# Optimization experiments

Measured on AMD Instinct MI355X. Metric: run time of the kernel, lower is better.

The kernel has to match this reference:

```python
import math
import jax
import jax.numpy as jnp
from jax import lax

D_MODEL = 2048
BATCH = 2
SEQ = 16384
DEPTH = 4
DEC_BATCH = 8
DEC_SEQ = 64
PAST_LEN = 1024

CHUNK = 64
Q_BLOCK = 128
N_SEGMENTS = 16
A_HEADS = 4
A_NOPE = 128
A_ROPE = 64
A_VDIM = 128
Q_LORA = 512
KV_LORA = 512
ROPE_THETA = 10000.0
B_HEADS = 4
B_DIM = 128
B_PREV_CHUNKS = 8
B_PAST = B_PREV_CHUNKS * CHUNK
B_REL_CLIP = 128
C_HEADS = 4
C_DIM = 128
HEAD_DIM_OUT = 128
N_OUT_HEADS = A_HEADS + B_HEADS + C_HEADS
MIX_WIDTH = N_OUT_HEADS * HEAD_DIM_OUT
D_FF = 5632
CONV_W = 3
EPS = 1e-6

B_WIDTH = B_HEADS * B_DIM
C_WIDTH = C_HEADS * C_DIM
IN_WIDTH = Q_LORA + KV_LORA + A_ROPE + 3 * B_WIDTH + 3 * C_WIDTH
IN_SPLITS = [Q_LORA, Q_LORA + KV_LORA, Q_LORA + KV_LORA + A_ROPE, Q_LORA + KV_LORA + A_ROPE + 3 * B_WIDTH]
A_SCALE = 1.0 / math.sqrt(A_NOPE + A_ROPE)
B_SCALE = 1.0 / math.sqrt(B_DIM)
C_SCALE = 1.0 / math.sqrt(C_DIM)


def rmsnorm(x, g):
    xf = x.astype(jnp.float32)
    y = xf * lax.rsqrt(jnp.mean(xf * xf, axis=-1, keepdims=True) + EPS)
    return (y * g.astype(jnp.float32)).astype(x.dtype)


def rope(x, pos):
    half = x.shape[-1] // 2
    inv = ROPE_THETA ** (-jnp.arange(half, dtype=jnp.float32) / half)
    ang = pos.astype(jnp.float32)[:, None] * inv[None, :]
    ang = ang.reshape(ang.shape[:1] + (1,) * (x.ndim - 3) + (half,))
    cos, sin = jnp.cos(ang), jnp.sin(ang)
    xf = x.astype(jnp.float32)
    x1, x2 = xf[..., :half], xf[..., half:]
    return jnp.concatenate([x1 * cos - x2 * sin, x1 * sin + x2 * cos], axis=-1).astype(x.dtype)


def key_positions(pos, n_past):
    past = pos[0] - n_past + jnp.arange(n_past, dtype=jnp.int32)
    return jnp.concatenate([past, pos])


def sweep_queries(attend, q_parts, q_pos, n_past):
    n_q = q_pos.shape[0]
    if n_q <= Q_BLOCK:
        return attend(q_parts, q_pos, n_past + n_q)
    nb = n_q // Q_BLOCK
    n_seg = min(N_SEGMENTS, nb)
    bounds = [(i * nb) // n_seg for i in range(n_seg + 1)]
    outs = []
    for b0, b1 in zip(bounds[:-1], bounds[1:]):
        nblk = b1 - b0
        lo, hi = b0 * Q_BLOCK, b1 * Q_BLOCK
        blocks = tuple(jnp.moveaxis(t[:, lo:hi].reshape((t.shape[0], nblk, Q_BLOCK) + t.shape[2:]), 1, 0)
                       for t in q_parts)
        out = lax.map(lambda a, e=n_past + hi: attend(a[0], a[1], e),
                      (blocks, q_pos[lo:hi].reshape(nblk, Q_BLOCK)))
        out = jnp.moveaxis(out, 0, 1)
        outs.append(out.reshape((out.shape[0], nblk * Q_BLOCK) + out.shape[3:]))
    return jnp.concatenate(outs, axis=1)


def mla_attend(q, q_pos, k, v, k_pos):
    s = jnp.einsum('bqhd,bkhd->bhqk', q, k).astype(jnp.float32) * A_SCALE
    mask = (k_pos[None, :] // CHUNK) <= (q_pos[:, None] // CHUNK)
    s = jnp.where(mask, s, -jnp.inf)
    e = jnp.exp(s - jnp.max(s, axis=-1, keepdims=True))
    denom = jnp.transpose(jnp.sum(e, axis=-1), (0, 2, 1))[..., None]
    o = jnp.einsum('bhqk,bkhd->bqhd', e.astype(v.dtype), v)
    return (o.astype(jnp.float32) / denom).astype(v.dtype)


def band_attend(q, k, v, q_pos, k_pos, valid, rel_bias):
    s = jnp.einsum('bnqhd,bnkhd->bnhqk', q, k).astype(jnp.float32) * B_SCALE
    rel = jnp.clip(q_pos[:, None] - k_pos[None, :], -B_REL_CLIP, B_REL_CLIP) + B_REL_CLIP
    s = s + rel_bias[:, rel].astype(jnp.float32)[None, None]
    qc, kc = q_pos // CHUNK, k_pos // CHUNK
    band = (kc[None, :] <= qc[:, None]) & (kc[None, :] >= qc[:, None] - B_PREV_CHUNKS)
    mask = band[None, None, None] & valid[None, :, None, None, :]
    p = jax.nn.softmax(jnp.where(mask, s, -jnp.inf), axis=-1)
    return jnp.einsum('bnhqk,bnkhd->bnqhd', p.astype(v.dtype), v)


def band_prompt(q, k, v, rel_bias):
    n_b, n_t, n_h, d = q.shape
    nc = n_t // CHUNK
    idx = jnp.arange(nc)[:, None] + jnp.arange(B_PREV_CHUNKS + 1)[None, :]

    def gather_band(t):
        tc = jnp.pad(t.reshape(n_b, nc, CHUNK, n_h, d), ((0, 0), (B_PREV_CHUNKS, 0), (0, 0), (0, 0), (0, 0)))
        return tc[:, idx].reshape(n_b, nc, (B_PREV_CHUNKS + 1) * CHUNK, n_h, d)

    q_pos = B_PAST + jnp.arange(CHUNK, dtype=jnp.int32)
    k_pos = jnp.arange((B_PREV_CHUNKS + 1) * CHUNK, dtype=jnp.int32)
    valid = jnp.repeat(idx >= B_PREV_CHUNKS, CHUNK, axis=1)
    out = band_attend(q.reshape(n_b, nc, CHUNK, n_h, d), gather_band(k), gather_band(v), q_pos, k_pos, valid, rel_bias)
    return out.reshape(n_b, n_t, n_h, d)


def band_sample(q, k, v, k_past, v_past, pos, rel_bias):
    k_pos = key_positions(pos, k_past.shape[1])
    k_all = jnp.concatenate([k_past, k], axis=1)[:, None]
    v_all = jnp.concatenate([v_past, v], axis=1)[:, None]
    valid = (k_pos >= 0)[None]
    return band_attend(q[:, None], k_all, v_all, pos, k_pos, valid, rel_bias)[:, 0]


def rev_cumsum_keys(L):
    n_k = L.shape[-1]
    pad = (-n_k) % Q_BLOCK
    Lp = jnp.pad(L, [(0, 0)] * (L.ndim - 1) + [(0, pad)])
    nk = Lp.shape[-1] // Q_BLOCK
    Lb = Lp.reshape(L.shape[:-1] + (nk, Q_BLOCK))
    ar = jnp.arange(Q_BLOCK)
    tri = (ar[None, :] >= ar[:, None]).astype(L.dtype)
    within = jnp.einsum('...nj,sj->...ns', Lb, tri, precision=lax.Precision.HIGHEST)
    an = jnp.arange(nk)
    tri_n = (an[None, :] > an[:, None]).astype(L.dtype)
    after = jnp.einsum('...n,mn->...m', jnp.sum(Lb, axis=-1), tri_n, precision=lax.Precision.HIGHEST)
    return (within + after[..., None]).reshape(Lp.shape)[..., :n_k]


def sb_attend(q, q_pos, k, v, k_pos):
    z = jnp.einsum('bqhd,bkhd->bhqk', q, k).astype(jnp.float32) * C_SCALE
    causal = k_pos[None, :] < q_pos[:, None]
    log_keep = jnp.where(causal, jax.nn.log_sigmoid(-z), 0.0)
    log_w = z + rev_cumsum_keys(log_keep)
    w = jnp.exp(jnp.where(causal, log_w, -jnp.inf))
    return jnp.einsum('bhqk,bkhd->bqhd', w.astype(v.dtype), v)


def conv_ffn(h, conv_past, w_up, w_conv, b_conv, w_down):
    n_t = h.shape[1]
    u = jnp.concatenate([conv_past, h @ w_up], axis=1)
    c = b_conv
    for i in range(CONV_W):
        c = c + w_conv[i] * u[:, i:i + n_t]
    a, g = jnp.split(c, 2, axis=-1)
    y = (jax.nn.silu(a) * g) @ w_down
    return y, u[:, u.shape[1] - (CONV_W - 1):]


def layer(x, pos, ckv_past, kr_past, bk_past, bv_past, ck_past, cv_past, conv_past,
          g_attn, w_in, g_q, w_uq, g_kv, w_uk, w_uv, rel_bias, g_heads, w_out,
          g_ffn, w_up, w_conv, b_conv, w_down, prompt):
    n_b, n_t, _ = x.shape
    h = rmsnorm(x, g_attn)
    cq, ckv_raw, kr_raw, qkv_b, qkv_c = jnp.split(h @ w_in, IN_SPLITS, axis=-1)

    q_a = (rmsnorm(cq, g_q) @ w_uq).reshape(n_b, n_t, A_HEADS, A_NOPE + A_ROPE)
    q_a = jnp.concatenate([q_a[..., :A_NOPE], rope(q_a[..., A_NOPE:], pos)], axis=-1)
    ckv = rmsnorm(ckv_raw, g_kv)
    krope = rope(kr_raw, pos)
    ckv_all = jnp.concatenate([ckv_past, ckv], axis=1)
    kr_all = jnp.concatenate([kr_past, krope], axis=1)
    n_past = ckv_past.shape[1]
    n_k = ckv_all.shape[1]
    ka_pos = key_positions(pos, n_past)
    k_a = jnp.concatenate([(ckv_all @ w_uk).reshape(n_b, n_k, A_HEADS, A_NOPE),
                           jnp.broadcast_to(kr_all[:, :, None], (n_b, n_k, A_HEADS, A_ROPE))], axis=-1)
    v_a = (ckv_all @ w_uv).reshape(n_b, n_k, A_HEADS, A_VDIM)
    out_a = sweep_queries(lambda qs, qp, e: mla_attend(qs[0], qp, k_a[:, :e], v_a[:, :e], ka_pos[:e]),
                          (q_a,), pos, n_past)

    qkv_b = qkv_b.reshape(n_b, n_t, 3, B_HEADS, B_DIM)
    q_b, k_b, v_b = qkv_b[:, :, 0], qkv_b[:, :, 1], qkv_b[:, :, 2]
    if prompt:
        out_b = band_prompt(q_b, k_b, v_b, rel_bias)
        rows = min(B_PAST, n_t)
        bk_new, bv_new = k_b[:, n_t - rows:], v_b[:, n_t - rows:]
    else:
        out_b = band_sample(q_b, k_b, v_b, bk_past, bv_past, pos, rel_bias)
        bk_new, bv_new = k_b, v_b

    qkv_c = qkv_c.reshape(n_b, n_t, 3, C_HEADS, C_DIM)
    q_c, k_c, v_c = qkv_c[:, :, 0], qkv_c[:, :, 1], qkv_c[:, :, 2]
    k_c_all = jnp.concatenate([ck_past, k_c], axis=1)
    v_c_all = jnp.concatenate([cv_past, v_c], axis=1)
    nc_past = ck_past.shape[1]
    kc_pos = key_positions(pos, nc_past)
    out_c = sweep_queries(lambda qs, qp, e: sb_attend(qs[0], qp, k_c_all[:, :e], v_c_all[:, :e], kc_pos[:e]),
                          (q_c,), pos, nc_past)

    heads = jnp.concatenate([out_a, out_b, out_c], axis=2)
    mixed = rmsnorm(heads, g_heads.reshape(N_OUT_HEADS, HEAD_DIM_OUT)).reshape(n_b, n_t, MIX_WIDTH)
    x = x + mixed @ w_out
    y, conv_new = conv_ffn(rmsnorm(x, g_ffn), conv_past, w_up, w_conv, b_conv, w_down)
    x = x + y
    return x, ckv, krope, bk_new, bv_new, k_c, v_c, conv_new


def setup_inputs(seed: int = 0) -> dict:
    key = jax.random.key(seed)
    ks = jax.random.split(key, 32)
    f32 = jnp.float32

    def nrm(k, shape, scale=1.0):
        return scale * jax.random.normal(k, shape, f32)

    def gain(k, shape):
        return 1.0 + 0.02 * jax.random.normal(k, shape, f32)

    r_b = min(B_PAST, PAST_LEN)
    return {
        'x_prompt': nrm(ks[0], (BATCH, SEQ, D_MODEL)),
        'x_sample': nrm(ks[1], (DEC_BATCH, DEC_SEQ, D_MODEL)),
        'cache_a_ckv': nrm(ks[2], (DEPTH, DEC_BATCH, PAST_LEN, KV_LORA)),
        'cache_a_krope': nrm(ks[3], (DEPTH, DEC_BATCH, PAST_LEN, A_ROPE)),
        'cache_b_k': nrm(ks[4], (DEPTH, DEC_BATCH, r_b, B_HEADS, B_DIM)),
        'cache_b_v': nrm(ks[5], (DEPTH, DEC_BATCH, r_b, B_HEADS, B_DIM)),
        'cache_c_k': nrm(ks[6], (DEPTH, DEC_BATCH, PAST_LEN, C_HEADS, C_DIM)),
        'cache_c_v': nrm(ks[7], (DEPTH, DEC_BATCH, PAST_LEN, C_HEADS, C_DIM)),
        'state_conv': nrm(ks[8], (DEPTH, DEC_BATCH, CONV_W - 1, 2 * D_FF)),
        'g_attn': gain(ks[9], (DEPTH, D_MODEL)),
        'w_in': nrm(ks[10], (DEPTH, D_MODEL, IN_WIDTH), D_MODEL ** -0.5),
        'g_q': gain(ks[11], (DEPTH, Q_LORA)),
        'w_uq': nrm(ks[12], (DEPTH, Q_LORA, A_HEADS * (A_NOPE + A_ROPE)), Q_LORA ** -0.5),
        'g_kv': gain(ks[13], (DEPTH, KV_LORA)),
        'w_uk': nrm(ks[14], (DEPTH, KV_LORA, A_HEADS * A_NOPE), KV_LORA ** -0.5),
# ... rest of the reference not shown
```

## Files before the change

kernel.hip:

```cpp
#include <hip/hip_runtime.h>
#include <cstdio>
#include <cstdint>

#define LAS __attribute__((address_space(3)))
#define GAS __attribute__((address_space(1)))
typedef unsigned short bf16_t;
typedef short bf16x8 __attribute__((ext_vector_type(8)));
typedef short s16x4 __attribute__((ext_vector_type(4)));
typedef float f32x2 __attribute__((ext_vector_type(2)));
typedef float f32x4 __attribute__((ext_vector_type(4)));
typedef float f32x16 __attribute__((ext_vector_type(16)));
typedef unsigned u32x2 __attribute__((ext_vector_type(2)));
typedef unsigned u32x4 __attribute__((ext_vector_type(4)));
typedef __bf16 bf16x2_t __attribute__((ext_vector_type(2)));

constexpr int DM = 2048, NB = 2, SEQ = 16384, DEPTH = 4, SB = 8, SS = 64, PAST = 1024;
constexpr int MP = NB * SEQ, MS = SB * SS, MT = MP + MS;
constexpr int CSTR = PAST + SS, BSTR = 512 + SS;
constexpr int MC = MP + SB * CSTR, MBB = MP + SB * BSTR;
constexpr int NIN = 4352, DFF = 5632, NUP = 2 * DFF, NMIX = 1536;
constexpr float EPS = 1e-6f;
constexpr float LOG2E = 1.4426950408889634f;
constexpr float SC_A = 0.07216878364870322f * LOG2E;
constexpr float SC_BC = 0.08838834764831845f * LOG2E;
// ... 18 lines not shown
constexpr size_t WS_HG = WS_WDN + (size_t)DM * DFF * 2;
constexpr size_t WS_H = WS_HG + 16384;
constexpr size_t WS_ATT = AL(WS_H + (size_t)(MT + 512) * DM * 2);
constexpr size_t WS_CQ = WS_ATT;
constexpr size_t WS_QA = WS_CQ + (size_t)MT * 512 * 2;
constexpr size_t WS_CKV = WS_QA + (size_t)MT * 768 * 2;
constexpr size_t WS_KR = WS_CKV + (size_t)MC * 512 * 2;
constexpr size_t WS_KA = WS_KR + (size_t)MC * 64 * 2;
constexpr size_t WS_VA = WS_KA + (size_t)MC * 512 * 2;
constexpr size_t WS_QB = WS_VA + (size_t)MC * 512 * 2;
constexpr size_t WS_KB = WS_QB + (size_t)MT * 512 * 2;
constexpr size_t WS_VB = WS_KB + (size_t)MBB * 512 * 2;
constexpr size_t WS_QC = WS_VB + (size_t)MBB * 512 * 2;
constexpr size_t WS_KC = WS_QC + (size_t)MT * 512 * 2;
constexpr size_t WS_VC = WS_KC + (size_t)MC * 512 * 2;
constexpr size_t WS_HEADS = WS_VC + (size_t)MC * 512 * 2;
constexpr size_t WS_ATT_END = WS_HEADS + (size_t)MT * NMIX * 2;
constexpr size_t WS_ACT = WS_ATT;
constexpr size_t WS_PART = AL((WS_ATT_END > WS_ACT + (size_t)MT * DFF * 2 ? WS_ATT_END : WS_ACT + (size_t)MT * DFF * 2) + 65536);
constexpr int NS_DOWN = 11, NS_OUT = 6;
constexpr size_t WS_SSQ = AL(WS_PART + (size_t)NS_DOWN * MS * DM * 4);
constexpr size_t SSQ_BYTES = (size_t)(DEPTH + 1) * 2 * MT * 4;
constexpr size_t WS_SSP = AL(WS_SSQ + SSQ_BYTES);
constexpr size_t WS_END = AL(WS_SSP + (size_t)MT * 32 * 4) + 65536;
static_assert(WS_END < (size_t)1000 * 1000 * 1000, "workspace map");

constexpr int CW_BAR = 4096;
constexpr int CW_Q = 16384;
constexpr int CW_KMAX = 65536;
constexpr int KMAXL_OFF = 131072 + 2048;
constexpr int XCH_OFF = 131072 + 4096;

constexpr int RING_BYTES = 131072, MISC_OFF = RING_BYTES + 320, LDS_BYTES = 147456;

__device__ __forceinline__ unsigned cvtpk(float lo, float hi) { f32x2 v = {lo, hi}; bf16x2_t b = __builtin_convertvector(v, bf16x2_t); return __builtin_bit_cast(unsigned, b); }
__device__ __forceinline__ float bf_lo(unsigned u) { return __uint_as_float(u << 16); }
__device__ __forceinline__ float bf_hi(unsigned u) { return __uint_as_float(u & 0xffff0000u); }
__device__ __forceinline__ float wave_sum(float v) {
#pragma unroll
    for (int o = 1; o < 64; o <<= 1) v += __shfl_xor(v, o);
    return v;
}
#define LDS_WAIT() asm volatile("s_waitcnt lgkmcnt(0)" ::: "memory")
#define VM_WAIT() asm volatile("s_waitcnt vmcnt(0)" ::: "memory")
__device__ __forceinline__ int fresh_tid() { int t = threadIdx.x; asm volatile("" : "+v"(t)); return t; }
namespace pg8 {
constexpr int BM = 256, BK = 64, HALF = 128, HTB = HALF * BK * 2, STAGE_BYTES = 8 * HTB, NXCD = 8, WGM = 4;
// ... 378 lines not shown
            const unsigned tg = og / nx;
            if (og + 1u == (tg + 1u) * nx) xb_add(&bar[XB_TOPGEN], 1u);
            else XB_SPIN(xb_ld(&bar[XB_TOPGEN]) == tg, bar);
            __builtin_amdgcn_fence(__ATOMIC_ACQUIRE, "agent");
            xb_add(&bar[XB_XGEN(b.x)], 1u);
            asm volatile("s_waitcnt vmcnt(0)" ::: "memory");
        } else {
            XB_SPIN(xb_ld(&bar[XB_XGEN(b.x)]) == gen, bar);
            __builtin_amdgcn_fence(__ATOMIC_ACQUIRE, "agent");
            asm volatile("s_waitcnt vmcnt(0)" ::: "memory");
        }
    }
    __syncthreads();
}

struct MapIn  { __device__ __forceinline__ int operator()(int c) const { if (c < 1024) return c; if (c < 1088) { const int i = c - 1024; return 4096 + 2 * (i & 31) + (i >> 5); } return c - 64; } };
struct MapUq  { __device__ __forceinline__ int operator()(int c) const { const int hd = c / 192, j = c - hd * 192; if (j < 128) return c; const int i = j - 128; return hd * 192 + 128 + 2 * (i & 31) + (i >> 5); } };
struct MapOff { int off; __device__ __forceinline__ int operator()(int c) const { return c + off; } };
struct MapUp  { __device__ __forceinline__ int operator()(int c) const { if (c < DFF) return 256 * (c >> 7) + (c & 127); const int d = c - DFF; return 256 * (d >> 7) + 128 + (d & 127); } };

template <class MAP>
__device__ __forceinline__ void transpose_item(const float* W, int K, int N, bf16_t* WT, LAS float* scr, int item, int lane, MAP map, const float* gk = nullptr) {
    const int nblk = N / 32, kb = item / nblk, nb = item - kb * nblk, k0 = 64 * kb, n0 = 32 * nb;
#pragma unroll 8
    for (int i = 0; i < 32; ++i) { const int kk = 2 * i + (lane >> 5); scr[kk * 33 + (lane & 31)] = __builtin_nontemporal_load(W + (size_t)(k0 + kk) * N + n0 + (lane & 31)); }
    LDS_WAIT(); asm volatile("" ::: "memory");
    const int c = lane & 7;
    f32x4 g0 = {1.f, 1.f, 1.f, 1.f}, g1 = g0;
    if (gk) { g0 = *(const f32x4*)(gk + k0 + 8 * c); g1 = *(const f32x4*)(gk + k0 + 8 * c + 4); }
#pragma unroll
    for (int j = 0; j < 4; ++j) { const int n = (lane >> 3) + 8 * j; const LAS float* s = scr + (8 * c) * 33 + n;
        u32x4 o; o.x = cvtpk(s[0 * 33] * g0[0], s[1 * 33] * g0[1]); o.y = cvtpk(s[2 * 33] * g0[2], s[3 * 33] * g0[3]); o.z = cvtpk(s[4 * 33] * g1[0], s[5 * 33] * g1[1]); o.w = cvtpk(s[6 * 33] * g1[2], s[7 * 33] * g1[3]);
        *(u32x4*)(WT + (size_t)map(n0 + n) * K + k0 + 8 * c) = o; }
    LDS_WAIT(); asm volatile("" ::: "memory");
}

__device__ __forceinline__ void prep_row_f32(const float* xrow, bf16_t* orow, float* ssq, int lane) {
    const f32x4* xr = (const f32x4*)xrow + lane;
    f32x4 v[8]; float s = 0.f;
#pragma unroll
    for (int j = 0; j < 8; ++j) v[j] = __builtin_nontemporal_load(xr + 64 * j);
#pragma unroll
    for (int j = 0; j < 8; ++j) s += (v[j][0] * v[j][0] + v[j][1] * v[j][1]) + (v[j][2] * v[j][2] + v[j][3] * v[j][3]);
    s = wave_sum(s);
    if (lane == 0) *ssq = s;
    u32x2* o8 = (u32x2*)orow + lane;
#pragma unroll
    for (int j = 0; j < 8; ++j) { u32x2 w; w.x = cvtpk(v[j][0], v[j][1]); w.y = cvtpk(v[j][2], v[j][3]); o8[64 * j] = w; }
// ... 96 lines not shown
typedef short v4i16_t __attribute__((ext_vector_type(4)));
#ifndef SM_THR
#define SM_THR 8.0f
#endif
constexpr int IMG_K = 0, IMG_V = 16384, IMG_R = 32768, SLOT_BYTES = 40960, NSLOT = 3;
constexpr int OFF_BIAS = NSLOT * SLOT_BYTES, OFF_SLOT = OFF_BIAS + 1040, OFF_DONE = OFF_SLOT + 16, STAGE_ROWB = 272, STAGE_WAVE = 32 * STAGE_ROWB;
static_assert(8 * STAGE_WAVE <= OFF_BIAS && OFF_DONE + 32 <= RING_BYTES, "attention LDS map");
struct Tens { const bf16_t* Q; int qpitch; const bf16_t* K; const bf16_t* KR; const bf16_t* V; bf16_t* HEADS; const float* gh; const float* bias; };
__device__ __forceinline__ s16x4 vtr(const LAS unsigned char* p) { return __builtin_bit_cast(s16x4, __builtin_amdgcn_ds_read_tr16_b64_v4i16((LAS v4i16_t*)p)); }
#define ATT_MFMA(a, b, c) __builtin_amdgcn_mfma_f32_32x32x16_bf16((a), (b), (c), 0, 0, 0)
#define ATT_BAR() do { asm volatile("s_waitcnt lgkmcnt(0)" ::: "memory"); __builtin_amdgcn_s_barrier(); asm volatile("" ::: "memory"); } while (0)

template <int VAR>
__device__ __forceinline__ void attn_unit(LAS unsigned char* lds, const Tens& T, int head, int qrow0, int nw, int krow0, int qrel0, float kmax2) {
    constexpr int DQK = VAR == 0 ? 192 : 128, KS = DQK / 16;
    const int tid = fresh_tid(), w = __builtin_amdgcn_readfirstlane(tid >> 6), lane = tid & 63, r = lane & 31, h = lane >> 5;
    const bool active = w < nw;
    const int qw = qrel0 + 32 * w;
    int t_lo = 0, t_hi;
    if (VAR == 0) t_hi = (qrel0 + 32 * (nw - 1)) >> 6;
    else if (VAR == 1) { t_lo = (qrel0 >> 6) - 8; if (t_lo < 0) t_lo = 0; t_hi = (qrel0 + 32 * (nw - 1)) >> 6; }
    else t_hi = (qrel0 + 32 * (nw - 1) + 30) >> 6;
    const int nt = t_hi - t_lo + 1;
    unsigned oK[2];
#pragma unroll
    for (int i = 0; i < 2; ++i) { const int p = 64 * (w + 8 * i) + lane, row = p >> 4, pos = p & 15, ch = pos ^ (((row & 3) << 2) | ((row >> 2) & 3));
        oK[i] = (unsigned)(((krow0 + row) * 512 + 128 * head + 8 * ch) * 2); }
    unsigned oR = 0;
    if (VAR == 0) { const int p = 64 * w + lane, row = p >> 3, pos = p & 7, ch = pos ^ ((row >> 1) & 7); oR = (unsigned)(((krow0 + row) * 64 + 8 * ch) * 2); }
    const char* gKb = (const char*)T.K; const char* gVb = (const char*)T.V; const char* gRb = (const char*)T.KR;
#define ATT_DMA(kt_, slot_) do { LAS unsigned char* sb_ = lds + (slot_) * SLOT_BYTES + w * 1024; \
        _Pragma("unroll") for (int i_ = 0; i_ < 2; ++i_) { \
            __builtin_amdgcn_global_load_lds((const unsigned*)(gKb + (size_t)(kt_) * 65536 + oK[i_]), (LAS unsigned*)(sb_ + IMG_K + i_ * 8192), 16, 0, 0); \
            __builtin_amdgcn_global_load_lds((const unsigned*)(gVb + (size_t)(kt_) * 65536 + oK[i_]), (LAS unsigned*)(sb_ + IMG_V + i_ * 8192), 16, 0, 0); } \
        if (VAR == 0) __builtin_amdgcn_global_load_lds((const unsigned*)(gRb + (size_t)(kt_) * 8192 + oR), (LAS unsigned*)(sb_ + IMG_R), 16, 0, 0); } while (0)
#define ATT_WAIT_TILE(more_) do { if (more_) { if (VAR == 0) asm volatile("s_waitcnt vmcnt(5)" ::: "memory"); else asm volatile("s_waitcnt vmcnt(4)" ::: "memory"); } else asm volatile("s_waitcnt vmcnt(0)" ::: "memory"); } while (0)
#define ATT_TILE(i_) ((VAR == 2) ? (t_hi - (i_)) : (t_lo + (i_)))
    ATT_DMA(ATT_TILE(0), 0); if (nt > 1) ATT_DMA(ATT_TILE(1), 1);
    bf16x8 qf[KS];
    { const bf16_t* qp = T.Q + (size_t)(qrow0 + 32 * (active ? w : 0) + r) * T.qpitch + head * DQK + 8 * h;
#pragma unroll
      for (int ds = 0; ds < KS; ++ds) qf[ds] = *(const bf16x8*)(qp + 16 * ds); }
    if (VAR == 1) { LAS float* bl = (LAS float*)(lds + OFF_BIAS); if (tid < 257) bl[tid] = T.bias[tid] * LOG2E; }
    volatile LAS int* doneit = (volatile LAS int*)(lds + OFF_DONE);
    float zb = 0.f;
    if (VAR == 2) {
        if (tid < 8) doneit[tid] = (tid < nw) ? 0x7fffffff : -1;
        float qs = 0.f;
#pragma unroll
        for (int ds = 0; ds < KS; ++ds)
#pragma unroll
            for (int e = 0; e < 8; ++e) { const float qv = __uint_as_float(((unsigned)(unsigned short)qf[ds][e]) << 16); qs += qv * qv; }
        qs += __shfl_xor(qs, 32);
        zb = sqrtf(qs * kmax2) * 1.02f + 1.0f;
    }
    bool wdone = false;
    asm volatile("s_waitcnt vmcnt(0)" ::: "memory");
    ATT_BAR();
    f32x16 o[4];
#pragma unroll
    for (int d = 0; d < 4; ++d)
#pragma unroll
        for (int i = 0; i < 16; ++i) o[d][i] = 0.f;
    float m_run = 0.f, l_run = 0.f, carry = 0.f; bool first = true;
    const int i16 = lane & 15, q4 = i16 >> 2, p4 = i16 & 3, blk = (lane >> 4) & 1;
    const int swl = ((r & 3) << 2) | ((r >> 2) & 3);
    const int krow = IMG_K + 256 * r, rrow = IMG_R + 128 * r, rsw = (r >> 1) & 7;
    const int vlow = 2 * blk + (p4 >> 1);
    const int vb0 = IMG_V + 256 * (4 * h + q4) + 16 * (vlow ^ (h & 3)) + 8 * (p4 & 1);
    const int vb1 = IMG_V + 256 * (4 * h + q4 + 8) + 16 * (vlow ^ ((h + 2) & 3)) + 8 * (p4 & 1);
    u32x4 pk[4];
#define ATT_PV(sl_) do { const LAS unsigned char* vs_ = (sl_); \
        _Pragma("unroll") for (int ks_ = 0; ks_ < 4; ++ks_) { const bf16x8 pf_ = __builtin_bit_cast(bf16x8, pk[ks_]); \
            _Pragma("unroll") for (int db_ = 0; db_ < 4; ++db_) { const int dx_ = ((db_ ^ q4) << 6) + 4096 * ks_; \
                const s16x4 lo_ = vtr(vs_ + vb0 + dx_), hi_ = vtr(vs_ + vb1 + dx_); const bf16x8 vf_ = __builtin_shufflevector(lo_, hi_, 0, 1, 2, 3, 4, 5, 6, 7); o[db_] = ATT_MFMA(vf_, pf_, o[db_]); } \
            asm volatile("" ::: "memory"); } } while (0)
    int slot = 0;
    for (int it = 0; it < nt; ++it) {
        if (VAR == 2 && it > 0) { int c = 0;
#pragma unroll
            for (int j = 0; j < 8; ++j) c += (doneit[j] < it) ? 1 : 0;
// ... 164 lines not shown
#define PHASE_MASK 0xFFFF
#endif
#ifndef WGM_RES
#define WGM_RES 4
#endif
#ifndef DUP_A
#define DUP_A 0
#endif
#ifndef DUP_UP
#define DUP_UP 0
#endif
#ifndef DUP_IN
#define DUP_IN 0
#endif
#ifndef DUP_W
#define DUP_W 0
#endif
#ifndef DUP_BC
#define DUP_BC 0
#endif
#ifndef DUP_N2
#define DUP_N2 0
#endif
struct Args { const float* in[25]; float* out; unsigned char* ws; };

constexpr int PTAB_OFF = RING_BYTES + 1024;
__device__ __forceinline__ const void* ldptr(volatile LAS unsigned long long* t_, int k) {
    unsigned tb = (unsigned)(size_t)t_; asm volatile("" : "+s"(tb));
    volatile LAS unsigned long long* t = (volatile LAS unsigned long long*)(size_t)tb;
    const unsigned long long v = t[k];
    const unsigned lo = (unsigned)__builtin_amdgcn_readfirstlane((int)(unsigned)v), hi = (unsigned)__builtin_amdgcn_readfirstlane((int)(unsigned)(v >> 32));
    return (const void*)(GAS const unsigned char*)(((unsigned long long)hi << 32) | lo);
}
#define P_IN(k) ((const float*)ldptr(ptab, (k)))
#define P_OUT() ((float*)ldptr(ptab, 25))
#define P_WS() ((unsigned char*)ldptr(ptab, 26))

__global__ void __launch_bounds__(512, 2) fwd_kernel(Args args) {
    extern __shared__ __attribute__((aligned(16))) unsigned char lds_raw[];
    LAS unsigned char* lds = (LAS unsigned char*)lds_raw;
    volatile LAS unsigned* MISC = (volatile LAS unsigned*)(lds + MISC_OFF);
    volatile LAS unsigned long long* ptab = (volatile LAS unsigned long long*)(lds + PTAB_OFF);
    const int tid = threadIdx.x;
    const int G = gridDim.x, NGW = G * 8;
    for (int u = tid; u < (LDS_BYTES - RING_BYTES) / 4; u += 512) ((LAS unsigned*)(lds + RING_BYTES))[u] = 0u;
    __syncthreads();
    if (tid < 25) ptab[tid] = (unsigned long long)args.in[tid];
    if (tid == 25) ptab[25] = (unsigned long long)args.out;
    if (tid == 26) ptab[26] = (unsigned long long)args.ws;
    __syncthreads();
    XcdBarrier bar = xcd_barrier_post((unsigned*)(args.ws + WS_CTL) + CW_BAR, MISC + 8);

    {
        f32x2* ROPE = (f32x2*)(P_WS() + WS_ROPE);
        for (int e = blockIdx.x * 512 + tid; e < SEQ * 32; e += G * 512) {
            const int pos = e >> 5, i = e & 31;
            const float ang = (float)pos * c_inv_freq[i];
            const double rev = (double)ang * 0.15915494309189535; const float fr = (float)(rev - floor(rev));
            ROPE[e] = (f32x2){__builtin_amdgcn_cosf(fr), __builtin_amdgcn_sinf(fr)};
        }
    }

    for (int l = 0; l < DEPTH; ++l) {
        if (PHASE_MASK & (1 << 0))
        for (int rep = 0; rep < 1 + DUP_W; ++rep)
        {
            const int tid = fresh_tid(), lane = tid & 63, wave = __builtin_amdgcn_readfirstlane(tid >> 6), gw = blockIdx.x * 8 + wave;
            unsigned char* ws = P_WS();
            LAS float* scr = (LAS float*)(lds + wave * 16384);
            constexpr int I_IN = 32 * 130, I_UQ = 8 * 24, I_UK = 8 * 16, I_OUT = 24 * 64, I_UP = 32 * 352, I_DN = 88 * 64, I_ALL = I_IN + I_UQ + 2 * I_UK + I_OUT + I_UP + I_DN;
            for (int it = gw; it < I_ALL; it += NGW) {
                int r = it;
                if (r < I_IN) { transpose_item(P_IN(10) + (size_t)l * DM * 4160, DM, 4160, (bf16_t*)(ws + WS_WIN), scr, r, lane, MapIn{}, P_IN(9) + (size_t)l * DM); continue; } r -= I_IN;
                if (r < I_UQ) { transpose_item(P_IN(12) + (size_t)l * 512 * 768, 512, 768, (bf16_t*)(ws + WS_WUQ), scr, r, lane, MapUq{}); continue; } r -= I_UQ;
                if (r < I_UK) { transpose_item(P_IN(14) + (size_t)l * 512 * 512, 512, 512, (bf16_t*)(ws + WS_WKV), scr, r, lane, MapOff{0}); continue; } r -= I_UK;
                if (r < I_UK) { transpose_item(P_IN(15) + (size_t)l * 512 * 512, 512, 512, (bf16_t*)(ws + WS_WKV), scr, r, lane, MapOff{512}); continue; } r -= I_UK;
                if (r < I_OUT) { transpose_item(P_IN(18) + (size_t)l * NMIX * DM, NMIX, DM, (bf16_t*)(ws + WS_WOUT), scr, r, lane, MapOff{0}); continue; } r -= I_OUT;
                if (r < I_UP) { transpose_item(P_IN(20) + (size_t)l * DM * NUP, DM, NUP, (bf16_t*)(ws + WS_WUP), scr, r, lane, MapUp{}, P_IN(19) + (size_t)l * DM); continue; } r -= I_UP;
                transpose_item(P_IN(23) + (size_t)l * DFF * DM, DFF, DM, (bf16_t*)(ws + WS_WDN), scr, r, lane, MapOff{0});
            }
            for (int it = gw; it < 40960; it += NGW) {
                if (it < 8192) { const int b = it >> 10, t = it & 1023; cvt_row512(P_IN(2) + ((size_t)(l * SB + b) * PAST + t) * 512, (bf16_t*)(ws + WS_CKV) + (size_t)(MP + b * CSTR + t) * 512, lane); }
                else if (it < 16384) { const int j = it - 8192, b = j >> 10, t = j & 1023;
                    if (lane < 32) { const float* s = P_IN(3) + ((size_t)(l * SB + b) * PAST + t) * 64; ((unsigned*)((bf16_t*)(ws + WS_KR) + (size_t)(MP + b * CSTR + t) * 64))[lane] = cvtpk(s[lane], s[lane + 32]); } }
                else if (it < 20480) { const int j = it - 16384, b = j >> 9, t = j & 511; cvt_row512(P_IN(4) + ((size_t)(l * SB + b) * 512 + t) * 512, (bf16_t*)(ws + WS_KB) + (size_t)(MP + b * BSTR + t) * 512, lane); }
                else if (it < 24576) { const int j = it - 20480, b = j >> 9, t = j & 511; cvt_row512(P_IN(5) + ((size_t)(l * SB + b) * 512 + t) * 512, (bf16_t*)(ws + WS_VB) + (size_t)(MP + b * BSTR + t) * 512, lane); }
                else if (it < 32768) { const int j = it - 24576, b = j >> 10, t = j & 1023; cvt_row512_kmax(P_IN(6) + ((size_t)(l * SB + b) * PAST + t) * 512, (bf16_t*)(ws + WS_KC) + (size_t)(MP + b * CSTR + t) * 512, lane, 2 + b, (LAS unsigned*)(lds + KMAXL_OFF)); }
                else { const int j = it - 32768, b = j >> 10, t = j & 1023; cvt_row512(P_IN(7) + ((size_t)(l * SB + b) * PAST + t) * 512, (bf16_t*)(ws + WS_VC) + (size_t)(MP + b * CSTR + t) * 512, lane); }
            }
            {
                bf16_t* XB = (bf16_t*)(ws + WS_H); float* ssq = (float*)(ws + WS_SSQ) + (size_t)(l * 2 + 0) * MT;
                if (l == 0) { const float* xp = P_IN(0); const float* xs = P_IN(1);
                    for (int m = gw; m < MT; m += NGW) prep_row_f32(m < MP ? xp + (size_t)m * DM : xs + (size_t)(m - MP) * DM, XB + (size_t)m * DM, ssq + m, lane); }
                else { const float* part = (const float*)(ws + WS_PART);
                    for (int m = MP + gw; m < MT; m += NGW) prep_row_bf(XB + (size_t)m * DM, ssq + m, lane, part + (size_t)(m - MP) * DM, NS_DOWN, (size_t)MS * DM);
                    ssq_reduce((const float*)(ws + WS_SSP), ssq, blockIdx.x * 512 + tid, G * 512); }
            }
            kmax_flush((LAS unsigned*)(lds + KMAXL_OFF), (unsigned*)(ws + WS_CTL) + CW_KMAX + l * 64, tid);
        }
        xcd_barrier(bar);

        if (PHASE_MASK & (1 << 1))
        for (int rep = 0; rep < 1 + DUP_IN; ++rep)
        {
            unsigned char* ws = P_WS();
            pg8::Gemm g{(const bf16_t*)(ws + WS_H), (const bf16_t*)(ws + WS_WIN), DM}; pg8::StaticOrder S; S.init(MT / 256, NIN / 256, G, (int)blockIdx.x, DM / 64);
            pg8::EpiIn E{ws, P_OUT(), l, (const float*)(ws + WS_SSQ) + (size_t)(l * 2 + 0) * MT};
            pg8::gemm_phase<pg8::EpiIn, pg8::StaticOrder, 0>(lds, g, S, E);
        }
        xcd_barrier(bar);

        if (PHASE_MASK & (1 << 2))
        {
            const int tid = fresh_tid(), lane = tid & 63, wave = __builtin_amdgcn_readfirstlane(tid >> 6), gw = blockIdx.x * 8 + wave;
            unsigned char* ws = P_WS(); float* out = P_OUT(); const float* gq = P_IN(11) + (size_t)l * 512; const float* gkv = P_IN(13) + (size_t)l * 512;
            bf16_t *CQ = (bf16_t*)(ws + WS_CQ), *CKV = (bf16_t*)(ws + WS_CKV), *KR = (bf16_t*)(ws + WS_KR); const f32x2* ROPE = (const f32x2*)(ws + WS_ROPE);
            const f32x4 gq0 = *((const f32x4*)gq + 2 * lane), gq1 = *((const f32x4*)gq + 2 * lane + 1), gk0 = *((const f32x4*)gkv + 2 * lane), gk1 = *((const f32x4*)gkv + 2 * lane + 1);
            const bf16_t* KC = (const bf16_t*)(ws + WS_KC);
            for (int m0 = 2 * gw; m0 < MT; m0 += 2 * NGW) {
                u32x4 rq[2], rk[2], rc[2]; unsigned rr[2] = {0u, 0u}; f32x2 cs[2] = {{0.f, 0.f}, {0.f, 0.f}}; int rowc[2];
#pragma unroll
                for (int j = 0; j < 2; ++j) { const int m = m0 + j; rowc[j] = pg8::map_c(m);
                    rq[j] = *((const u32x4*)(CQ + (size_t)m * 512) + lane); rk[j] = *((const u32x4*)(CKV + (size_t)rowc[j] * 512) + lane); rc[j] = *((const u32x4*)(KC + (size_t)rowc[j] * 512) + lane);
                    if (lane < 32) { const int pos = m >= MP ? PAST + ((m - MP) & 63) : (m & (SEQ - 1)); rr[j] = *((const unsigned*)(KR + (size_t)rowc[j] * 64) + lane); cs[j] = ROPE[(size_t)pos * 32 + lane]; } }
#pragma unroll
                for (int j = 0; j < 2; ++j) { const int m = m0 + j; const bool smp = m >= MP; const int ms = m - MP;
                    norm512_regs(rq[j], gq0, gq1, CQ + (size_t)m * 512, nullptr, lane);
                    float* ockv = smp ? out + O_SACKV + ((size_t)l * MS + ms) * 512 : out + O_PACKV + ((size_t)l * MP + m) * 512;
                    norm512_regs(rk[j], gk0, gk1, CKV + (size_t)rowc[j] * 512, ockv, lane);
                    if (lane < 32) {
                        const float x1 = bf_lo(rr[j]), x2 = bf_hi(rr[j]);
                        const float o1 = x1 * cs[j][0] - x2 * cs[j][1], o2 = x1 * cs[j][1] + x2 * cs[j][0];
                        *((unsigned*)(KR + (size_t)rowc[j] * 64) + lane) = cvtpk(o1, o2);
                        float* okr = smp ? out + O_SAKR + ((size_t)l * MS + ms) * 64 : out + O_PAKR + ((size_t)l * MP + m) * 64;
                        okr[lane] = o1; okr[lane + 32] = o2;
                    }
                    {
                        const u32x4 r = rc[j];
                        const float v[8] = {bf_lo(r.x), bf_hi(r.x), bf_lo(r.y), bf_hi(r.y), bf_lo(r.z), bf_hi(r.z), bf_lo(r.w), bf_hi(r.w)};
                        kmax_row(v, smp ? 2 + (ms >> 6) : (m >> 14), (LAS unsigned*)(lds + KMAXL_OFF), lane);
                    }
                }
            }
            kmax_flush((LAS unsigned*)(lds + KMAXL_OFF), (unsigned*)(ws + WS_CTL) + CW_KMAX + l * 64, tid);
        }
        xcd_barrier(bar);

        if (PHASE_MASK & (1 << 3))
        {
            unsigned char* ws = P_WS();
            pg8::Gemm g{(const bf16_t*)(ws + WS_CQ), (const bf16_t*)(ws + WS_WUQ), 512}; pg8::StaticOrder S; S.init(MT / 256, 3, G, (int)blockIdx.x, 8);
            pg8::EpiQ E{(bf16_t*)(ws + WS_QA), (const f32x2*)(ws + WS_ROPE)};
            pg8::gemm_phase<pg8::EpiQ, pg8::StaticOrder, 0>(lds, g, S, E);
        }
        if (PHASE_MASK & (1 << 4))
        {
            unsigned char* ws = P_WS();
            pg8::Gemm g{(const bf16_t*)(ws + WS_CKV), (const bf16_t*)(ws + WS_WKV), 512}; pg8::StaticOrder S; S.init(MC / 256, 4, G, (int)blockIdx.x, 8);
            pg8::EpiKV E{(bf16_t*)(ws + WS_KA), (bf16_t*)(ws + WS_VA)};
            pg8::gemm_phase<pg8::EpiKV, pg8::StaticOrder, 0>(lds, g, S, E);
        }
        xcd_barrier(bar);

        if (PHASE_MASK & (1 << 5))
        for (int rep = 0; rep < 1 + DUP_BC; ++rep)
        {   unsigned char* ws = P_WS();
            att::Tens T{(const bf16_t*)(ws + WS_QC), 512, (const bf16_t*)(ws + WS_KC), nullptr, (const bf16_t*)(ws + WS_VC), (bf16_t*)(ws + WS_HEADS), nullptr, nullptr};
            att::attn_queue<2>(lds, T, (unsigned*)(ws + WS_CTL) + CW_Q + ((rep ? 12 + l : l * 3 + 0) * 8) * 64, (int)bar.x, P_IN(17) + (size_t)l * NMIX, P_IN(16) + (size_t)l * 4 * 257, (const unsigned*)(ws + WS_CTL) + CW_KMAX + l * 64); }
        if (PHASE_MASK & (1 << 6))
        for (int rep = 0; rep < 1 + DUP_A; ++rep)
        {   unsigned char* ws = P_WS();
            att::Tens T{(const bf16_t*)(ws + WS_QA), 768, (const bf16_t*)(ws + WS_KA), (const bf16_t*)(ws + WS_KR), (const bf16_t*)(ws + WS_VA), (bf16_t*)(ws + WS_HEADS), nullptr, nullptr};
            att::attn_queue<0>(lds, T, (unsigned*)(ws + WS_CTL) + CW_Q + ((rep ? 16 + l : l * 3 + 1) * 8) * 64, (int)bar.x, P_IN(17) + (size_t)l * NMIX, P_IN(16) + (size_t)l * 4 * 257, nullptr); }
        if (PHASE_MASK & (1 << 7))
        for (int rep = 0; rep < 1 + DUP_BC; ++rep)
        {   unsigned char* ws = P_WS();
            att::Tens T{(const bf16_t*)(ws + WS_QB), 512, (const bf16_t*)(ws + WS_KB), nullptr, (const bf16_t*)(ws + WS_VB), (bf16_t*)(ws + WS_HEADS), nullptr, nullptr};
            att::attn_queue<1>(lds, T, (unsigned*)(ws + WS_CTL) + CW_Q + ((rep ? 20 + l : l * 3 + 2) * 8) * 64, (int)bar.x, P_IN(17) + (size_t)l * NMIX, P_IN(16) + (size_t)l * 4 * 257, nullptr); }
        xcd_barrier(bar);

        if (PHASE_MASK & (1 << 8))
        {
            unsigned char* ws = P_WS();
            pg8::Gemm g{(const bf16_t*)(ws + WS_HEADS), (const bf16_t*)(ws + WS_WOUT), NMIX}; pg8::TailOrder S; S.init(MP / 256, MS / 256, DM / 256, G, (int)blockIdx.x, NMIX / 64, NS_OUT, WGM_RES);
            pg8::EpiRes E{(bf16_t*)(ws + WS_H), (float*)(ws + WS_PART), NMIX / 64, (float*)(ws + WS_SSP)};
            pg8::gemm_phase<pg8::EpiRes, pg8::TailOrder, 0>(lds, g, S, E);
        }
        xcd_barrier(bar);

        if (PHASE_MASK & (1 << 9))
        for (int rep = 0; rep < 1 + DUP_N2; ++rep)
        {
            const int tid = fresh_tid(), lane = tid & 63, wave = __builtin_amdgcn_readfirstlane(tid >> 6), gw = blockIdx.x * 8 + wave;
            unsigned char* ws = P_WS(); bf16_t* XB = (bf16_t*)(ws + WS_H); const float* part = (const float*)(ws + WS_PART);
            float* ssq = (float*)(ws + WS_SSQ) + (size_t)(l * 2 + 1) * MT;
            for (int m = MP + gw; m < MT; m += NGW) prep_row_bf(XB + (size_t)m * DM, ssq + m, lane, part + (size_t)(m - MP) * DM, NS_OUT, (size_t)MS * DM);
            ssq_reduce((const float*)(ws + WS_SSP), ssq, blockIdx.x * 512 + tid, G * 512);
        }
        xcd_barrier(bar);

        if (PHASE_MASK & (1 << 10))
        for (int rep = 0; rep < 1 + DUP_UP; ++rep)
        {
            unsigned char* ws = P_WS(); float* out = P_OUT();
            pg8::Gemm g{(const bf16_t*)(ws + WS_H) - 2 * DM, (const bf16_t*)(ws + WS_WUP), DM}; pg8::StaticOrder S; S.init(132, NUP / 256, G, (int)blockIdx.x, DM / 64);
            pg8::EpiUp E{(bf16_t*)(ws + WS_ACT), P_IN(21) + (size_t)l * 3 * NUP, P_IN(22) + (size_t)l * NUP, (float*)(ws + WS_SIDE), out + O_PCONV + (size_t)l * NB * 2 * NUP, out + O_SCONV + (size_t)l * SB * 2 * NUP, (const float*)(ws + WS_SSQ) + (size_t)(l * 2 + 1) * MT, lds + XCH_OFF};
            pg8::gemm_phase<pg8::EpiUp, pg8::StaticOrder, 2>(lds, g, S, E);
        }
        xcd_barrier(bar);

        if (PHASE_MASK & (1 << 12))
        {
            const int tid = fresh_tid();
            unsigned char* ws = P_WS(); const float* w_conv = P_IN(21); const float* b_conv = P_IN(22); const float* state_conv = P_IN(8); bf16_t* ACT = (bf16_t*)(ws + WS_ACT);
            for (int e = blockIdx.x * 512 + tid; e < 20 * DFF; e += G * 512) {
                const int rs = e / DFF, j = e - rs * DFF, sq = rs >> 1, ts = rs & 1;
                const float* sd = (const float*)(ws + WS_SIDE) + (size_t)sq * 2 * NUP; const float* wc3 = w_conv + (size_t)l * 3 * NUP; const float* bc = b_conv + (size_t)l * NUP;
                float cv[2];
#pragma unroll
                for (int part = 0; part < 2; ++part) { const int col = part * DFF + j;
                    float s0 = 0.f, s1 = 0.f; if (sq >= 2) { const float* st = state_conv + ((size_t)l * SB + (sq - 2)) * 2 * NUP; s0 = st[col]; s1 = st[NUP + col]; }
                    const float ut = sd[ts * NUP + col], u1 = ts ? sd[col] : s1, u2 = ts ? s1 : s0;
                    cv[part] = bc[col] + wc3[col] * u2 + wc3[NUP + col] * u1 + wc3[2 * NUP + col] * ut; }
                const int row = (sq < 2 ? sq * SEQ : MP + (sq - 2) * SS) + ts;
                const float r = cv[0] * __builtin_amdgcn_rcpf(1.f + __expf(-cv[0])) * cv[1];
                ACT[(size_t)row * DFF + j] = (bf16_t)(cvtpk(r, 0.f) & 0xffffu);
            }
        }
        xcd_barrier(bar);

        if (PHASE_MASK & (1 << 11))
        {
            unsigned char* ws = P_WS();
            pg8::Gemm g{(const bf16_t*)(ws + WS_ACT), (const bf16_t*)(ws + WS_WDN), DFF}; pg8::TailOrder S; S.init(MP / 256, MS / 256, DM / 256, G, (int)blockIdx.x, DFF / 64, NS_DOWN, WGM_RES);
            pg8::EpiRes E{(bf16_t*)(ws + WS_H), (float*)(ws + WS_PART), DFF / 64, (float*)(ws + WS_SSP)};
            pg8::gemm_phase<pg8::EpiRes, pg8::TailOrder, 0>(lds, g, S, E);
        }
        xcd_barrier(bar);
    }
    {
        const int tid = fresh_tid(), lane = tid & 63, wave = __builtin_amdgcn_readfirstlane(tid >> 6), gw = blockIdx.x * 8 + wave;
        float* Y = P_OUT(); const float* gfin = P_IN(24);
        unsigned char* ws = P_WS(); const bf16_t* XB = (const bf16_t*)(ws + WS_H); const float* part = (const float*)(ws + WS_PART); const float* ssp = (const float*)(ws + WS_SSP);
        for (int m = gw; m < MT; m += NGW) { if (m < MP) final_row(XB + (size_t)m * DM, Y + (size_t)m * DM, gfin, lane, ssp + (size_t)m * 32); else final_row(XB + (size_t)m * DM, Y + (size_t)m * DM, gfin, lane, nullptr, part + (size_t)(m - MP) * DM, NS_DOWN, (size_t)MS * DM); }
    }
}

extern "C" void kernel_launch(void* const* d_in, const int* in_sizes, int n_in, void* d_out, int out_size, void* d_ws, size_t ws_size, hipStream_t stream) {
    static int grid = 0;
    if (grid == 0) {
        if (n_in != 25 || (size_t)out_size != O_END || ws_size < WS_END) { fprintf(stderr, "kernel_launch: unexpected sizes (n_in %d, out %d, ws %zu; need out %zu, ws >= %zu); nothing launched\n", n_in, out_size, ws_size, (size_t)O_END, (size_t)WS_END); grid = -1; return; }
        int dev = 0, cus = 0, per_cu = 0;
        if (hipGetDevice(&dev) != hipSuccess || hipDeviceGetAttribute(&cus, hipDeviceAttributeMultiprocessorCount, dev) != hipSuccess) { grid = -1; return; }
        if (hipFuncSetAttribute((const void*)fwd_kernel, hipFuncAttributeMaxDynamicSharedMemorySize, LDS_BYTES) != hipSuccess) { fprintf(stderr, "kernel_launch: hipFuncSetAttribute failed\n"); grid = -1; return; }
        if (hipOccupancyMaxActiveBlocksPerMultiprocessor(&per_cu, (const void*)fwd_kernel, 512, LDS_BYTES) != hipSuccess || per_cu < 1) fprintf(stderr, "kernel_launch: occupancy query reports %d\n", per_cu);
        (void)hipGetLastError();
        grid = cus;
// ... 9 lines not shown
```

Baseline: 15.05 ms.

## Prefetch next layer's weight transposes into idle blocks via double-buffered weights

Adds a second workspace copy of the transposed bf16 weights, alternating by layer parity. Blocks left idle by tile-count remainders in the input-projection and up-projection GEMM phases use that slack to transpose part of the next layer's weights. The per-layer weight phase then handles only the remaining items. It also batches the transpose loads into registers before the LDS stores, and moves the attention Q-fragment load ahead of the first K/V tile DMA. The cost is extra workspace and register pressure, and the transpose work the idle blocks actually absorb depends on the FILL constants.

```diff
diff --git a/kernel.hip b/kernel.hip
--- a/kernel.hip
+++ b/kernel.hip
@@ -64,7 +64,9 @@
 constexpr size_t WS_SSQ = AL(WS_PART + (size_t)NS_DOWN * MS * DM * 4);
 constexpr size_t SSQ_BYTES = (size_t)(DEPTH + 1) * 2 * MT * 4;
 constexpr size_t WS_SSP = AL(WS_SSQ + SSQ_BYTES);
-constexpr size_t WS_END = AL(WS_SSP + (size_t)MT * 32 * 4) + 65536;
+constexpr size_t WS_W2 = AL(WS_SSP + (size_t)MT * 32 * 4) + 65536;
+constexpr size_t WALT = WS_W2 - WS_WIN;
+constexpr size_t WS_END = AL(WS_W2 + (WS_HG - WS_WIN)) + 65536;
 static_assert(WS_END < (size_t)1000 * 1000 * 1000, "workspace map");
 
 constexpr int CW_BAR = 4096;
@@ -489,8 +491,11 @@
 template <class MAP>
 __device__ __forceinline__ void transpose_item(const float* W, int K, int N, bf16_t* WT, LAS float* scr, int item, int lane, MAP map, const float* gk = nullptr) {
     const int nblk = N / 32, kb = item / nblk, nb = item - kb * nblk, k0 = 64 * kb, n0 = 32 * nb;
-#pragma unroll 8
-    for (int i = 0; i < 32; ++i) { const int kk = 2 * i + (lane >> 5); scr[kk * 33 + (lane & 31)] = __builtin_nontemporal_load(W + (size_t)(k0 + kk) * N + n0 + (lane & 31)); }
+    float tv[32];
+#pragma unroll
+    for (int i = 0; i < 32; ++i) { const int kk = 2 * i + (lane >> 5); tv[i] = __builtin_nontemporal_load(W + (size_t)(k0 + kk) * N + n0 + (lane & 31)); }
+#pragma unroll
+    for (int i = 0; i < 32; ++i) { const int kk = 2 * i + (lane >> 5); scr[kk * 33 + (lane & 31)] = tv[i]; }
     LDS_WAIT(); asm volatile("" ::: "memory");
     const int c = lane & 7;
     f32x4 g0 = {1.f, 1.f, 1.f, 1.f}, g1 = g0;
@@ -633,6 +638,10 @@
     else if (VAR == 1) { t_lo = (qrel0 >> 6) - 8; if (t_lo < 0) t_lo = 0; t_hi = (qrel0 + 32 * (nw - 1)) >> 6; }
     else t_hi = (qrel0 + 32 * (nw - 1) + 30) >> 6;
     const int nt = t_hi - t_lo + 1;
+    bf16x8 qf[KS];
+    { const bf16_t* qp = T.Q + (size_t)(qrow0 + 32 * (active ? w : 0) + r) * T.qpitch + head * DQK + 8 * h;
+#pragma unroll
+      for (int ds = 0; ds < KS; ++ds) qf[ds] = *(const bf16x8*)(qp + 16 * ds); }
     unsigned oK[2];
 #pragma unroll
     for (int i = 0; i < 2; ++i) { const int p = 64 * (w + 8 * i) + lane, row = p >> 4, pos = p & 15, ch = pos ^ (((row & 3) << 2) | ((row >> 2) & 3));
@@ -647,11 +656,6 @@
         if (VAR == 0) __builtin_amdgcn_global_load_lds((const unsigned*)(gRb + (size_t)(kt_) * 8192 + oR), (LAS unsigned*)(sb_ + IMG_R), 16, 0, 0); } while (0)
 #define ATT_WAIT_TILE(more_) do { if (more_) { if (VAR == 0) asm volatile("s_waitcnt vmcnt(5)" ::: "memory"); else asm volatile("s_waitcnt vmcnt(4)" ::: "memory"); } else asm volatile("s_waitcnt vmcnt(0)" ::: "memory"); } while (0)
 #define ATT_TILE(i_) ((VAR == 2) ? (t_hi - (i_)) : (t_lo + (i_)))
-    ATT_DMA(ATT_TILE(0), 0); if (nt > 1) ATT_DMA(ATT_TILE(1), 1);
-    bf16x8 qf[KS];
-    { const bf16_t* qp = T.Q + (size_t)(qrow0 + 32 * (active ? w : 0) + r) * T.qpitch + head * DQK + 8 * h;
-#pragma unroll
-      for (int ds = 0; ds < KS; ++ds) qf[ds] = *(const bf16x8*)(qp + 16 * ds); }
     if (VAR == 1) { LAS float* bl = (LAS float*)(lds + OFF_BIAS); if (tid < 257) bl[tid] = T.bias[tid] * LOG2E; }
     volatile LAS int* doneit = (volatile LAS int*)(lds + OFF_DONE);
     float zb = 0.f;
@@ -667,7 +671,8 @@
     }
     bool wdone = false;
     asm volatile("s_waitcnt vmcnt(0)" ::: "memory");
-    ATT_BAR();
+    ATT_DMA(ATT_TILE(0), 0); if (nt > 1) ATT_DMA(ATT_TILE(1), 1);
+    ATT_WAIT_TILE(nt > 1); ATT_BAR();
     f32x16 o[4];
 #pragma unroll
     for (int d = 0; d < 4; ++d)
@@ -878,6 +883,12 @@
 #ifndef DUP_N2
 #define DUP_N2 0
 #endif
+#ifndef FILL_IN
+#define FILL_IN 8
+#endif
+#ifndef FILL_UP
+#define FILL_UP 11
+#endif
 struct Args { const float* in[25]; float* out; unsigned char* ws; };
 
 constexpr int PTAB_OFF = RING_BYTES + 1024;
@@ -917,24 +928,34 @@
         }
     }
 
+    constexpr int I_IN = 32 * 130, I_UQ = 8 * 24, I_UK = 8 * 16, I_OUT = 24 * 64, I_UP = 32 * 352, I_DN = 88 * 64, I_ALL = I_IN + I_UQ + 2 * I_UK + I_OUT + I_UP + I_DN;
+    auto w_items = [&](int lt, int wv, int stride, int lo, int hi) __attribute__((always_inline)) {
+        const int tid = fresh_tid(), lane = tid & 63, wave = __builtin_amdgcn_readfirstlane(tid >> 6);
+        unsigned char* ws = P_WS() + ((lt & 1) ? WALT : 0);
+        LAS float* scr = (LAS float*)(lds + wave * 16384);
+        for (int it = lo + wv; it < hi; it += stride) {
+            int r = it;
+            if (r < I_IN) { transpose_item(P_IN(10) + (size_t)lt * DM * 4160, DM, 4160, (bf16_t*)(ws + WS_WIN), scr, r, lane, MapIn{}, P_IN(9) + (size_t)lt * DM); continue; } r -= I_IN;
+            if (r < I_UQ) { transpose_item(P_IN(12) + (size_t)lt * 512 * 768, 512, 768, (bf16_t*)(ws + WS_WUQ), scr, r, lane, MapUq{}); continue; } r -= I_UQ;
+            if (r < I_UK) { transpose_item(P_IN(14) + (size_t)lt * 512 * 512, 512, 512, (bf16_t*)(ws + WS_WKV), scr, r, lane, MapOff{0}); continue; } r -= I_UK;
+            if (r < I_UK) { transpose_item(P_IN(15) + (size_t)lt * 512 * 512, 512, 512, (bf16_t*)(ws + WS_WKV), scr, r, lane, MapOff{512}); continue; } r -= I_UK;
+            if (r < I_OUT) { transpose_item(P_IN(18) + (size_t)lt * NMIX * DM, NMIX, DM, (bf16_t*)(ws + WS_WOUT), scr, r, lane, MapOff{0}); continue; } r -= I_OUT;
+            if (r < I_UP) { transpose_item(P_IN(20) + (size_t)lt * DM * NUP, DM, NUP, (bf16_t*)(ws + WS_WUP), scr, r, lane, MapUp{}, P_IN(19) + (size_t)lt * DM); continue; } r -= I_UP;
+            transpose_item(P_IN(23) + (size_t)lt * DFF * DM, DFF, DM, (bf16_t*)(ws + WS_WDN), scr, r, lane, MapOff{0});
+        }
+    };
+    const int idle_in = (MT / 256 * (NIN / 256)) % G, idle_up = (132 * (NUP / 256)) % G;
+    const int n_in = idle_in ? (G - idle_in) * 8 : 0, n_up = idle_up ? (G - idle_up) * 8 : 0;
+    int F1 = n_in * FILL_IN; if (F1 > I_ALL) F1 = I_ALL;
+    int F2 = F1 + n_up * FILL_UP; if (F2 > I_ALL) F2 = I_ALL;
+
     for (int l = 0; l < DEPTH; ++l) {
         if (PHASE_MASK & (1 << 0))
         for (int rep = 0; rep < 1 + DUP_W; ++rep)
         {
             const int tid = fresh_tid(), lane = tid & 63, wave = __builtin_amdgcn_readfirstlane(tid >> 6), gw = blockIdx.x * 8 + wave;
             unsigned char* ws = P_WS();
-            LAS float* scr = (LAS float*)(lds + wave * 16384);
-            constexpr int I_IN = 32 * 130, I_UQ = 8 * 24, I_UK = 8 * 16, I_OUT = 24 * 64, I_UP = 32 * 352, I_DN = 88 * 64, I_ALL = I_IN + I_UQ + 2 * I_UK + I_OUT + I_UP + I_DN;
-            for (int it = gw; it < I_ALL; it += NGW) {
-                int r = it;
-                if (r < I_IN) { transpose_item(P_IN(10) + (size_t)l * DM * 4160, DM, 4160, (bf16_t*)(ws + WS_WIN), scr, r, lane, MapIn{}, P_IN(9) + (size_t)l * DM); continue; } r -= I_IN;
-                if (r < I_UQ) { transpose_item(P_IN(12) + (size_t)l * 512 * 768, 512, 768, (bf16_t*)(ws + WS_WUQ), scr, r, lane, MapUq{}); continue; } r -= I_UQ;
-                if (r < I_UK) { transpose_item(P_IN(14) + (size_t)l * 512 * 512, 512, 512, (bf16_t*)(ws + WS_WKV), scr, r, lane, MapOff{0}); continue; } r -= I_UK;
-                if (r < I_UK) { transpose_item(P_IN(15) + (size_t)l * 512 * 512, 512, 512, (bf16_t*)(ws + WS_WKV), scr, r, lane, MapOff{512}); continue; } r -= I_UK;
-                if (r < I_OUT) { transpose_item(P_IN(18) + (size_t)l * NMIX * DM, NMIX, DM, (bf16_t*)(ws + WS_WOUT), scr, r, lane, MapOff{0}); continue; } r -= I_OUT;
-                if (r < I_UP) { transpose_item(P_IN(20) + (size_t)l * DM * NUP, DM, NUP, (bf16_t*)(ws + WS_WUP), scr, r, lane, MapUp{}, P_IN(19) + (size_t)l * DM); continue; } r -= I_UP;
-                transpose_item(P_IN(23) + (size_t)l * DFF * DM, DFF, DM, (bf16_t*)(ws + WS_WDN), scr, r, lane, MapOff{0});
-            }
+            w_items(l, gw, NGW, l == 0 ? 0 : F2, I_ALL);
             for (int it = gw; it < 40960; it += NGW) {
                 if (it < 8192) { const int b = it >> 10, t = it & 1023; cvt_row512(P_IN(2) + ((size_t)(l * SB + b) * PAST + t) * 512, (bf16_t*)(ws + WS_CKV) + (size_t)(MP + b * CSTR + t) * 512, lane); }
                 else if (it < 16384) { const int j = it - 8192, b = j >> 10, t = j & 1023;
@@ -960,9 +981,10 @@
         for (int rep = 0; rep < 1 + DUP_IN; ++rep)
         {
             unsigned char* ws = P_WS();
-            pg8::Gemm g{(const bf16_t*)(ws + WS_H), (const bf16_t*)(ws + WS_WIN), DM}; pg8::StaticOrder S; S.init(MT / 256, NIN / 256, G, (int)blockIdx.x, DM / 64);
+            pg8::Gemm g{(const bf16_t*)(ws + WS_H), (const bf16_t*)(ws + ((l & 1) ? WALT : 0) + WS_WIN), DM}; pg8::StaticOrder S; S.init(MT / 256, NIN / 256, G, (int)blockIdx.x, DM / 64);
             pg8::EpiIn E{ws, P_OUT(), l, (const float*)(ws + WS_SSQ) + (size_t)(l * 2 + 0) * MT};
             pg8::gemm_phase<pg8::EpiIn, pg8::StaticOrder, 0>(lds, g, S, E);
+            if (rep == 0 && l + 1 < DEPTH && idle_in && (int)blockIdx.x >= idle_in) { __syncthreads(); w_items(l + 1, ((int)blockIdx.x - idle_in) * 8 + __builtin_amdgcn_readfirstlane((int)(fresh_tid() >> 6)), n_in, 0, F1); }
         }
         xcd_barrier(bar);
 
@@ -1005,14 +1027,14 @@
         if (PHASE_MASK & (1 << 3))
         {
             unsigned char* ws = P_WS();
-            pg8::Gemm g{(const bf16_t*)(ws + WS_CQ), (const bf16_t*)(ws + WS_WUQ), 512}; pg8::StaticOrder S; S.init(MT / 256, 3, G, (int)blockIdx.x, 8);
+            pg8::Gemm g{(const bf16_t*)(ws + WS_CQ), (const bf16_t*)(ws + ((l & 1) ? WALT : 0) + WS_WUQ), 512}; pg8::StaticOrder S; S.init(MT / 256, 3, G, (int)blockIdx.x, 8);
             pg8::EpiQ E{(bf16_t*)(ws + WS_QA), (const f32x2*)(ws + WS_ROPE)};
             pg8::gemm_phase<pg8::EpiQ, pg8::StaticOrder, 0>(lds, g, S, E);
         }
         if (PHASE_MASK & (1 << 4))
         {
             unsigned char* ws = P_WS();
-            pg8::Gemm g{(const bf16_t*)(ws + WS_CKV), (const bf16_t*)(ws + WS_WKV), 512}; pg8::StaticOrder S; S.init(MC / 256, 4, G, (int)blockIdx.x, 8);
+            pg8::Gemm g{(const bf16_t*)(ws + WS_CKV), (const bf16_t*)(ws + ((l & 1) ? WALT : 0) + WS_WKV), 512}; pg8::StaticOrder S; S.init(MC / 256, 4, G, (int)blockIdx.x, 8);
             pg8::EpiKV E{(bf16_t*)(ws + WS_KA), (bf16_t*)(ws + WS_VA)};
             pg8::gemm_phase<pg8::EpiKV, pg8::StaticOrder, 0>(lds, g, S, E);
         }
@@ -1038,7 +1060,7 @@
         if (PHASE_MASK & (1 << 8))
         {
             unsigned char* ws = P_WS();
-            pg8::Gemm g{(const bf16_t*)(ws + WS_HEADS), (const bf16_t*)(ws + WS_WOUT), NMIX}; pg8::TailOrder S; S.init(MP / 256, MS / 256, DM / 256, G, (int)blockIdx.x, NMIX / 64, NS_OUT, WGM_RES);
+            pg8::Gemm g{(const bf16_t*)(ws + WS_HEADS), (const bf16_t*)(ws + ((l & 1) ? WALT : 0) + WS_WOUT), NMIX}; pg8::TailOrder S; S.init(MP / 256, MS / 256, DM / 256, G, (int)blockIdx.x, NMIX / 64, NS_OUT, WGM_RES);
             pg8::EpiRes E{(bf16_t*)(ws + WS_H), (float*)(ws + WS_PART), NMIX / 64, (float*)(ws + WS_SSP)};
             pg8::gemm_phase<pg8::EpiRes, pg8::TailOrder, 0>(lds, g, S, E);
         }
@@ -1059,9 +1081,10 @@
         for (int rep = 0; rep < 1 + DUP_UP; ++rep)
         {
             unsigned char* ws = P_WS(); float* out = P_OUT();
-            pg8::Gemm g{(const bf16_t*)(ws + WS_H) - 2 * DM, (const bf16_t*)(ws + WS_WUP), DM}; pg8::StaticOrder S; S.init(132, NUP / 256, G, (int)blockIdx.x, DM / 64);
+            pg8::Gemm g{(const bf16_t*)(ws + WS_H) - 2 * DM, (const bf16_t*)(ws + ((l & 1) ? WALT : 0) + WS_WUP), DM}; pg8::StaticOrder S; S.init(132, NUP / 256, G, (int)blockIdx.x, DM / 64);
             pg8::EpiUp E{(bf16_t*)(ws + WS_ACT), P_IN(21) + (size_t)l * 3 * NUP, P_IN(22) + (size_t)l * NUP, (float*)(ws + WS_SIDE), out + O_PCONV + (size_t)l * NB * 2 * NUP, out + O_SCONV + (size_t)l * SB * 2 * NUP, (const float*)(ws + WS_SSQ) + (size_t)(l * 2 + 1) * MT, lds + XCH_OFF};
             pg8::gemm_phase<pg8::EpiUp, pg8::StaticOrder, 2>(lds, g, S, E);
+            if (rep == 0 && l + 1 < DEPTH && idle_up && (int)blockIdx.x >= idle_up) { __syncthreads(); w_items(l + 1, ((int)blockIdx.x - idle_up) * 8 + __builtin_amdgcn_readfirstlane((int)(fresh_tid() >> 6)), n_up, F1, F2); }
         }
         xcd_barrier(bar);
 
@@ -1088,7 +1111,7 @@
         if (PHASE_MASK & (1 << 11))
         {
             unsigned char* ws = P_WS();
-            pg8::Gemm g{(const bf16_t*)(ws + WS_ACT), (const bf16_t*)(ws + WS_WDN), DFF}; pg8::TailOrder S; S.init(MP / 256, MS / 256, DM / 256, G, (int)blockIdx.x, DFF / 64, NS_DOWN, WGM_RES);
+            pg8::Gemm g{(const bf16_t*)(ws + WS_ACT), (const bf16_t*)(ws + ((l & 1) ? WALT : 0) + WS_WDN), DFF}; pg8::TailOrder S; S.init(MP / 256, MS / 256, DM / 256, G, (int)blockIdx.x, DFF / 64, NS_DOWN, WGM_RES);
             pg8::EpiRes E{(bf16_t*)(ws + WS_H), (float*)(ws + WS_PART), DFF / 64, (float*)(ws + WS_SSP)};
             pg8::gemm_phase<pg8::EpiRes, pg8::TailOrder, 0>(lds, g, S, E);
         }
```

After: 14.98 ms. Within noise of the previous version (-0.5%).
